# Optimization experiments

Hardware: AMD Instinct MI355X
Metric: run time of the kernel (lower is better)

Reference implementation:

```python
"""Bidirectional hybrid encoder trunk: DEPTH post-norm (DeepNorm) residual layers.

Each layer:
  z = x @ w_in  (one combined input projection, columns partitioned into head groups)
  head group A (8 heads): multi-head latent attention (DeepSeek-V3 style) with low-rank
      compressed q and kv, RMSNorm on the latents, decoupled rotary key shared over heads,
      dense bidirectional softmax attention swept over 128-query blocks.
  head group B (8 channel blocks): Griffin recurrent branch: centred width-4 depthwise
      conv -> bidirectional RG-LRU (separate gates / decay per direction, summed),
      multiplied by a GeLU gate branch.
  y = concat(A, B) @ w_out;  x = LN(alpha * x + y)
  x = LN(alpha * x + relu(x @ w_up)^2 @ w_down)

Inputs: x (BATCH, SEQ, D_MODEL) float32, positions (BATCH, SEQ) int32, per-layer
parameters stacked on a leading DEPTH axis. Output: (BATCH, SEQ, D_MODEL).
"""
import jax
import jax.numpy as jnp
from jax import lax

D_MODEL = 2048
BATCH = 8
SEQ = 4096
DEPTH = 4

ATTN_HEADS = 8
QK_NOPE_DIM = 128
QK_ROPE_DIM = 64
QK_HEAD_DIM = QK_NOPE_DIM + QK_ROPE_DIM
V_HEAD_DIM = 128
Q_LORA_RANK = 512
KV_LORA_RANK = 512
ATTN_WIDTH = ATTN_HEADS * V_HEAD_DIM
ROPE_THETA = 10000.0
Q_BLOCK = 128

LRU_WIDTH = D_MODEL - ATTN_WIDTH
LRU_BLOCKS = 8
LRU_BLOCK_DIM = LRU_WIDTH // LRU_BLOCKS
LRU_C = 8.0
CONV_WIDTH = 4
CONV_LEFT = 2
N_DIRS = 2

D_FF = 4 * D_MODEL

LN_EPS = 1e-5
RMS_EPS = 1e-6
DEEPNORM_ALPHA = (2.0 * DEPTH) ** 0.25
DEEPNORM_BETA = (8.0 * DEPTH) ** -0.25

IN_WIDTH = Q_LORA_RANK + KV_LORA_RANK + QK_ROPE_DIM + 2 * LRU_WIDTH
SPLIT_POINTS = (
    Q_LORA_RANK,
    Q_LORA_RANK + KV_LORA_RANK,
    Q_LORA_RANK + KV_LORA_RANK + QK_ROPE_DIM,
    Q_LORA_RANK + KV_LORA_RANK + QK_ROPE_DIM + LRU_WIDTH,
)


def layer_norm(x, g, b):
    xf = x.astype(jnp.float32)
    mu = jnp.mean(xf, axis=-1, keepdims=True)
    xc = xf - mu
    var = jnp.mean(xc * xc, axis=-1, keepdims=True)
    return (xc * lax.rsqrt(var + LN_EPS) * g.astype(jnp.float32) + b.astype(jnp.float32)).astype(x.dtype)


def rms_norm(x, g):
    xf = x.astype(jnp.float32)
    ms = jnp.mean(xf * xf, axis=-1, keepdims=True)
    return (xf * lax.rsqrt(ms + RMS_EPS) * g.astype(jnp.float32)).astype(x.dtype)


def rope_tables(positions):
    inv_freq = ROPE_THETA ** (-jnp.arange(0, QK_ROPE_DIM, 2, dtype=jnp.float32) / QK_ROPE_DIM)
    ang = positions.astype(jnp.float32)[..., None] * inv_freq
    return jnp.cos(ang), jnp.sin(ang)


def apply_rotary(x, cos, sin):
    xf = x.astype(jnp.float32)
    x1, x2 = jnp.split(xf, 2, axis=-1)
    return jnp.concatenate([x1 * cos - x2 * sin, x2 * cos + x1 * sin], axis=-1).astype(x.dtype)


def mla_heads(c_q, c_kv, k_pe, cos, sin, q_norm_g, kv_norm_g, w_uq, w_ukv):
    B, S, _ = c_q.shape
    q = (rms_norm(c_q, q_norm_g) @ w_uq).reshape(B, S, ATTN_HEADS, QK_HEAD_DIM)
    q_nope, q_pe = jnp.split(q, [QK_NOPE_DIM], axis=-1)
    q_pe = apply_rotary(q_pe, cos[:, :, None, :], sin[:, :, None, :])
    q = jnp.concatenate([q_nope, q_pe], axis=-1)
    kv = (rms_norm(c_kv, kv_norm_g) @ w_ukv).reshape(B, S, ATTN_HEADS, QK_NOPE_DIM + V_HEAD_DIM)
    k_nope, v = jnp.split(kv, [QK_NOPE_DIM], axis=-1)
    k_pe = apply_rotary(k_pe, cos, sin)
    k = jnp.concatenate(
        [k_nope, jnp.broadcast_to(k_pe[:, :, None, :], (B, S, ATTN_HEADS, QK_ROPE_DIM))], axis=-1)
    scale = QK_HEAD_DIM ** -0.5
    n_blk = S // Q_BLOCK
    q_blocks = q.reshape(B, n_blk, Q_BLOCK, ATTN_HEADS, QK_HEAD_DIM).transpose(1, 0, 2, 3, 4)

    def attend_block(qb):
        s = jnp.einsum('bqhd,bkhd->bhqk', qb, k).astype(jnp.float32) * scale
        p = jax.nn.softmax(s, axis=-1).astype(v.dtype)
        return jnp.einsum('bhqk,bkhd->bqhd', p, v)

    o = lax.map(attend_block, q_blocks)
    return o.transpose(1, 0, 2, 3, 4).reshape(B, S, ATTN_WIDTH)


def centred_depthwise_conv(x, w, b):
    S = x.shape[1]
    xp = jnp.pad(x, ((0, 0), (CONV_LEFT, CONV_WIDTH - 1 - CONV_LEFT), (0, 0)))
    y = xp[:, 0:S] * w[0]
    for tap in range(1, CONV_WIDTH):
        y = y + xp[:, tap:tap + S] * w[tap]
    return y + b


def lru_combine(left, right):
    a1, b1 = left
    a2, b2 = right
    return a1 * a2, a2 * b1 + b2


def rg_lru_bidirectional(x, w_a, b_a, w_i, b_i, lam):
    B, S, W = x.shape
    xf = x.astype(jnp.float32)
    xb = xf.reshape(B, S, LRU_BLOCKS, LRU_BLOCK_DIM)
    outs = []
    for d in range(N_DIRS):
        r = jax.nn.sigmoid(jnp.einsum('bshi,hij->bshj', xb, w_a[d].astype(jnp.float32))
                           + b_a[d].astype(jnp.float32)).reshape(B, S, W)
        i = jax.nn.sigmoid(jnp.einsum('bshi,hij->bshj', xb, w_i[d].astype(jnp.float32))
                           + b_i[d].astype(jnp.float32)).reshape(B, S, W)
        log_a = -LRU_C * r * jax.nn.softplus(-lam[d].astype(jnp.float32))
        a = jnp.exp(log_a)
        u = jnp.sqrt(-jnp.expm1(2.0 * log_a)) * (i * xf)
        _, h = lax.associative_scan(lru_combine, (a, u), axis=1, reverse=(d == 1))
        outs.append(h)
    return (outs[0] + outs[1]).astype(x.dtype)


def setup_inputs(seed: int = 0) -> dict:
    key = jax.random.key(seed)
    ks = jax.random.split(key, 28)

    def normal(k, shape, std):
        return jax.random.normal(k, shape, jnp.float32) * std

    x = normal(ks[0], (BATCH, SEQ, D_MODEL), 1.0)
    offs = jax.random.randint(ks[1], (BATCH, 1), 0, SEQ, dtype=jnp.int32)
    positions = (jnp.arange(SEQ, dtype=jnp.int32)[None, :] + offs).astype(jnp.int32)
    ln_in_g = 1.0 + normal(ks[2], (D_MODEL,), 0.01)
    ln_in_b = normal(ks[3], (D_MODEL,), 0.01)

    w_in = normal(ks[4], (DEPTH, D_MODEL, IN_WIDTH), D_MODEL ** -0.5)
    q_norm_g = 1.0 + normal(ks[5], (DEPTH, Q_LORA_RANK), 0.01)
    kv_norm_g = 1.0 + normal(ks[6], (DEPTH, KV_LORA_RANK), 0.01)
    w_uq = normal(ks[7], (DEPTH, Q_LORA_RANK, ATTN_HEADS * QK_HEAD_DIM), Q_LORA_RANK ** -0.5)
    kv_col_scale = jnp.tile(jnp.concatenate([jnp.ones((QK_NOPE_DIM,), jnp.float32),
                                             jnp.full((V_HEAD_DIM,), DEEPNORM_BETA, jnp.float32)]),
                            ATTN_HEADS)
    w_ukv = normal(ks[8], (DEPTH, KV_LORA_RANK, ATTN_HEADS * (QK_NOPE_DIM + V_HEAD_DIM)),
                   KV_LORA_RANK ** -0.5) * kv_col_scale

    conv_w = normal(ks[9], (DEPTH, CONV_WIDTH, LRU_WIDTH), CONV_WIDTH ** -0.5)
    conv_b = normal(ks[10], (DEPTH, LRU_WIDTH), 0.01)
    rg_w_a = normal(ks[11], (DEPTH, N_DIRS, LRU_BLOCKS, LRU_BLOCK_DIM, LRU_BLOCK_DIM), LRU_BLOCK_DIM ** -0.5)
    rg_b_a = normal(ks[12], (DEPTH, N_DIRS, LRU_BLOCKS, LRU_BLOCK_DIM), 0.01)
    rg_w_i = normal(ks[13], (DEPTH, N_DIRS, LRU_BLOCKS, LRU_BLOCK_DIM, LRU_BLOCK_DIM), LRU_BLOCK_DIM ** -0.5)
    rg_b_i = normal(ks[14], (DEPTH, N_DIRS, LRU_BLOCKS, LRU_BLOCK_DIM), 0.01)
    a_c = jax.random.uniform(ks[15], (DEPTH, N_DIRS, LRU_WIDTH), jnp.float32, 0.9, 0.999)
    s = a_c ** (1.0 / LRU_C)
    rg_lambda = jnp.log(s) - jnp.log1p(-s)

    w_out = normal(ks[16], (DEPTH, D_MODEL, D_MODEL), D_MODEL ** -0.5 * DEEPNORM_BETA)
    ln1_g = 1.0 + normal(ks[17], (DEPTH, D_MODEL), 0.01)
    ln1_b = normal(ks[18], (DEPTH, D_MODEL), 0.01)
    w_up = normal(ks[19], (DEPTH, D_MODEL, D_FF), D_MODEL ** -0.5)
    w_down = normal(ks[20], (DEPTH, D_FF, D_MODEL), D_FF ** -0.5 * DEEPNORM_BETA)
    ln2_g = 1.0 + normal(ks[21], (DEPTH, D_MODEL), 0.01)
    ln2_b = normal(ks[22], (DEPTH, D_MODEL), 0.01)
    return {
        'x': x, 'positions': positions, 'ln_in_g': ln_in_g, 'ln_in_b': ln_in_b,
        'w_in': w_in, 'q_norm_g': q_norm_g, 'kv_norm_g': kv_norm_g, 'w_uq': w_uq, 'w_ukv': w_ukv,
        'conv_w': conv_w, 'conv_b': conv_b, 'rg_w_a': rg_w_a, 'rg_b_a': rg_b_a,
        'rg_w_i': rg_w_i, 'rg_b_i': rg_b_i, 'rg_lambda': rg_lambda,
        'w_out': w_out, 'ln1_g': ln1_g, 'ln1_b': ln1_b,
        'w_up': w_up, 'w_down': w_down, 'ln2_g': ln2_g, 'ln2_b': ln2_b,
    }


def reference(x, positions, ln_in_g, ln_in_b, w_in, q_norm_g, kv_norm_g, w_uq, w_ukv,
              conv_w, conv_b, rg_w_a, rg_b_a, rg_w_i, rg_b_i, rg_lambda,
              w_out, ln1_g, ln1_b, w_up, w_down, ln2_g, ln2_b):
    cos, sin = rope_tables(positions)
    h = layer_norm(x, ln_in_g, ln_in_b)
    for l in range(DEPTH):
        z = h @ w_in[l]
        c_q, c_kv, k_pe, x_lru, g_lru = jnp.split(z, SPLIT_POINTS, axis=-1)
        y_attn = mla_heads(c_q, c_kv, k_pe, cos, sin, q_norm_g[l], kv_norm_g[l], w_uq[l], w_ukv[l])
        x_conv = centred_depthwise_conv(x_lru, conv_w[l], conv_b[l])
        y_lru = jax.nn.gelu(g_lru) * rg_lru_bidirectional(
            x_conv, rg_w_a[l], rg_b_a[l], rg_w_i[l], rg_b_i[l], rg_lambda[l])
        y = jnp.concatenate([y_attn, y_lru], axis=-1) @ w_out[l]
        h = layer_norm(DEEPNORM_ALPHA * h + y, ln1_g[l], ln1_b[l])
        f = jnp.square(jax.nn.relu(h @ w_up[l])) @ w_down[l]
        h = layer_norm(DEEPNORM_ALPHA * h + f, ln2_g[l], ln2_b[l])
    return h
```

## Files before the change

kernel.hip:

```cpp
#include <hip/hip_runtime.h>
#include <hip/hip_cooperative_groups.h>
#include <cstdio>
#include <cstdint>
namespace cg = cooperative_groups;

#define LAS __attribute__((address_space(3)))
typedef unsigned short bf16_t;
typedef short bf16x8 __attribute__((ext_vector_type(8)));
typedef short s16x4 __attribute__((ext_vector_type(4)));
typedef float f32x4 __attribute__((ext_vector_type(4)));
typedef float f32x2 __attribute__((ext_vector_type(2)));
typedef float f32x16 __attribute__((ext_vector_type(16)));
typedef unsigned u32x4 __attribute__((ext_vector_type(4)));
typedef unsigned u32x2 __attribute__((ext_vector_type(2)));

constexpr int M_ = 32768, DM = 2048, SEQ = 4096, NBATCH = 8, DEPTH = 4;
constexpr int NIN = 3136, NINP = 3328, DFF = 8192;
constexpr float ALPHA = 1.6817928305074290f;
constexpr float LN_EPS = 1e-5f, RMS_EPS = 1e-6f;
constexpr size_t MiB = 1ull << 20;
constexpr size_t WS_HB = 0;
constexpr size_t WS_W = 128 * MiB;
constexpr size_t W_IN = WS_W, W_UQ = W_IN + (size_t)NINP * 2048 * 2, W_UKV = W_UQ + 1536ull * 512 * 2, W_G = W_UKV + 2048ull * 512 * 2,
                 W_OUT = W_G + 8ull * 512 * 128 * 2, W_UP = W_OUT + 2048ull * 2048 * 2, W_DN = W_UP + 8192ull * 2048 * 2, W_END = W_DN + 8192ull * 2048 * 2;
// ... 260 lines not shown
                    const f32x4 a0 = acc[ai][0][m][0] * r, a1 = acc[ai][0][m][1] * r, b0 = acc[ai][1][m][0] * r, b1 = acc[ai][1][m][1] * r;
                    *(u32x4*)(q + (size_t)row * 1536 + 1024 + head * 64 + 8 * fq) = pack8(a0 * c0[j] - b0 * s0[j], a1 * c1[j] - b1 * s1[j]);
                    *(u32x4*)(q + (size_t)row * 1536 + 1024 + head * 64 + 32 + 8 * fq) = pack8(b0 * c0[j] + a0 * s0[j], b1 * c1[j] + a1 * s1[j]); } }
        }
    }
};
struct EpiKV {
    static constexpr bool PERM = true;
    bf16_t* kv; const float* ssq;
    __device__ __forceinline__ void operator()(Acc& acc, const Unit& u, int wr, int wc, int fr, int fq) const {
        const int row0 = u.pm * 256 + wr * 64 + fr, col0 = u.pn * 256 + wc * 32 + 8 * fq;
        float rs[8]; rows_rstd(ssq + 8, row0, rs);
#pragma unroll
        for (int ai = 0; ai < 2; ++ai)
#pragma unroll
            for (int m = 0; m < 4; ++m) { const int row = row0 + ai * 128 + m * 16; const float r = rs[ai * 4 + m];
#pragma unroll
                for (int bj = 0; bj < 2; ++bj) *(u32x4*)(kv + (size_t)row * 2048 + col0 + bj * 128) = pack8(acc[ai][bj][m][0] * r, acc[ai][bj][m][1] * r); }
    }
};
struct EpiGate {
    static constexpr bool PERM = true;
    unsigned* au; const bf16_t* xc; const float *ba, *bi, *sp;
    __device__ __forceinline__ void operator()(Acc& acc, const Unit& u, int wr, int wc, int fr, int fq) const {
        const int row0 = u.pm * 256 + wr * 64 + fr, d = u.pn, ch0 = u.z * 128 + wc * 32 + 8 * fq;
        unsigned* aud = au + (size_t)d * M_ * 1024;
#pragma unroll
        for (int n = 0; n < 2; ++n) {
            const int ch = ch0 + 4 * n;
            const f32x4 bav = *(const f32x4*)(ba + d * 1024 + ch), biv = *(const f32x4*)(bi + d * 1024 + ch), spv = *(const f32x4*)(sp + d * 1024 + ch) * (-8.0f * 1.4426950408889634f);
            u32x2 xws[8];
#pragma unroll
            for (int k = 0; k < 8; ++k) xws[k] = *(const u32x2*)(xc + (size_t)(row0 + (k >> 2) * 128 + (k & 3) * 16) * 1024 + ch);
#pragma unroll
            for (int ai = 0; ai < 2; ++ai)
#pragma unroll
                for (int m = 0; m < 4; ++m) { const int row = row0 + ai * 128 + m * 16;
                    const u32x2 xw = xws[ai * 4 + m];
                    const float xv[4] = {bf_lo(xw.x), bf_hi(xw.x), bf_lo(xw.y), bf_hi(xw.y)};
                    u32x4 o;
#pragma unroll
                    for (int j = 0; j < 4; ++j) {
                        const float r = sigmoidf_(acc[ai][0][m][n][j] + bav[j]);
                        const float ig = sigmoidf_(acc[ai][1][m][n][j] + biv[j]);
                        const float a = __builtin_amdgcn_exp2f(r * spv[j]);
                        const float oma = 1.0f - a;
                        const float uu = __builtin_amdgcn_sqrtf(oma * (1.0f + a)) * ig * xv[j];
                        o[j] = cvt_pk_bf16(oma, uu); }
                    *(u32x4*)(aud + (size_t)row * 1024 + ch) = o; }
        }
    }
};
#ifndef RES_PF
#define RES_PF 1
#endif
struct EpiRes {
    static constexpr bool PERM = false;
    const float* src; float* out; bf16_t* hb; const fix_t* st_old; const float *g, *b; fix_t* st_new;
    __device__ __forceinline__ void operator()(Acc& acc, const Unit& u, int wr, int wc, int fr, int fq) const {
        const int row0 = u.pm * 256 + wr * 64 + fr, col0 = u.pn * 256 + wc * 32 + 4 * fq;
        f32x4 gv[4], bv[4], P[RES_PF + 1][4]; float mus[8], rss[8];
#pragma unroll
        for (int h = 0; h < 2; ++h) { fix_t r1[4], r2[4];
#pragma unroll
            for (int k = 0; k < 4; ++k) { const int row = row0 + h * 128 + k * 16; r1[k] = st_old[row]; r2[k] = st_old[M_ + row]; }
#pragma unroll
            for (int k = 0; k < 4; ++k) { mus[h * 4 + k] = from_fix(r1[k]) * (1.0f / 2048.0f); rss[h * 4 + k] = __builtin_amdgcn_rsqf(from_fix(r2[k]) * (1.0f / 2048.0f) - mus[h * 4 + k] * mus[h * 4 + k] + LN_EPS); } }
#pragma unroll
        for (int c = 0; c < 4; ++c) { gv[c] = *(const f32x4*)(g + col0 + (c >> 1) * 128 + (c & 1) * 16); bv[c] = *(const f32x4*)(b + col0 + (c >> 1) * 128 + (c & 1) * 16); }
#define RES_LOAD(k) do { const size_t off_ = (size_t)(row0 + ((k) >> 2) * 128 + ((k) & 3) * 16) * 2048 + col0; _Pragma("unroll") for (int c = 0; c < 4; ++c) P[(k) % (RES_PF + 1)][c] = *(const f32x4*)(src + off_ + (c >> 1) * 128 + (c & 1) * 16); } while (0)
#pragma unroll
        for (int k = 0; k < RES_PF; ++k) RES_LOAD(k);
#pragma unroll
        for (int k = 0; k < 8; ++k) {
            if (k + RES_PF < 8) RES_LOAD(k + RES_PF);
            const int ai = k >> 2, m = k & 3; const size_t off = (size_t)(row0 + ai * 128 + m * 16) * 2048 + col0;
            const float mu = mus[k], rs = rss[k];
            float a1 = 0.f, a2 = 0.f;
#pragma unroll
            for (int c = 0; c < 4; ++c) { const int cc = (c >> 1) * 128 + (c & 1) * 16;
                const f32x4 v = ((P[k % (RES_PF + 1)][c] - mu) * rs * gv[c] + bv[c]) * ALPHA + acc[ai][c >> 1][m][c & 1];
                *(f32x4*)(out + off + cc) = v; u32x2 w; w.x = cvt_pk_bf16(v[0], v[1]); w.y = cvt_pk_bf16(v[2], v[3]); *(u32x2*)(hb + off + cc) = w;
                a1 += (v[0] + v[1]) + (v[2] + v[3]); a2 += (v[0] * v[0] + v[1] * v[1]) + (v[2] * v[2] + v[3] * v[3]); }
            a1 = sum_fq(a1); a2 = sum_fq(a2);
            { const int row = row0 + ai * 128 + m * 16; if (fq == 0) fix_add(st_new + row, a1); else if (fq == 1) fix_add(st_new + M_ + row, a2); }
        }
#undef RES_LOAD
    }
};
struct EpiUp {
    static constexpr bool PERM = true;
    bf16_t* f; const fix_t* st; const float *cs, *bw;
    __device__ __forceinline__ void operator()(Acc& acc, const Unit& u, int wr, int wc, int fr, int fq) const {
        const int row0 = u.pm * 256 + wr * 64 + fr, col0 = u.pn * 256 + wc * 32 + 8 * fq;
        ln_correct<true>(acc, st, cs, bw, row0, col0);
#pragma unroll
        for (int ai = 0; ai < 2; ++ai)
#pragma unroll
            for (int m = 0; m < 4; ++m) { const int row = row0 + ai * 128 + m * 16;
#pragma unroll
                for (int bj = 0; bj < 2; ++bj) { f32x4 v0 = acc[ai][bj][m][0], v1 = acc[ai][bj][m][1];
#pragma unroll
                    for (int j = 0; j < 4; ++j) { const float a = fmaxf(v0[j], 0.f), b = fmaxf(v1[j], 0.f); v0[j] = a * a; v1[j] = b * b; }
                    *(u32x4*)(f + (size_t)row * 8192 + col0 + bj * 128) = pack8(v0, v1); } }
    }
};

namespace att {
constexpr int NW = 8, QBLK = 32, KVBLK = 64;
constexpr float SCALE = 0.07216878364870323f;
constexpr float THR = 8.f;
#ifndef ATT_SDEPTH
#define ATT_SDEPTH 1
#endif
constexpr int SDEPTH = ATT_SDEPTH;
constexpr int SHM_V = KVBLK * 128 * 2, SHM_K = KVBLK * 128 * 2, SHM_R = KVBLK * 64 * 2;
constexpr int OFF_V = 0, OFF_K = 2 * SHM_V, OFF_R = OFF_K + 2 * SHM_K, OFF_WS = OFF_R + 2 * SHM_R, OFF_QR = OFF_WS + NW * 64 * 4, SHM_ATTN = OFF_QR + 256 * 128;
#define KSWZ(row, colB) ((row) * 256 + ((colB) ^ (((row) & 7) << 4)))
#define RSWZ(row, colB) ((row) * 128 + ((colB) ^ (((row) & 7) << 4)))
#define SBAR() __builtin_amdgcn_sched_barrier(0)
__device__ __forceinline__ int crow(int r, int hi) { return (r & 3) + 8 * (r >> 2) + 4 * hi; }
__device__ __forceinline__ void partialSM(f32x16& p0, f32x16& p1, float& m_reg, float& mn, float& alpha) {
    constexpr float C = SCALE * 1.4426950408889634f;
    float pmax = p0[0];
#pragma unroll
    for (int r = 1; r < 16; ++r) pmax = fmaxf(pmax, p0[r]);
#pragma unroll
    for (int r = 0; r < 16; ++r) pmax = fmaxf(pmax, p1[r]);
    { auto rr = __builtin_amdgcn_permlane32_swap(__float_as_uint(pmax), __float_as_uint(pmax), false, false);
      pmax = fmaxf(__uint_as_float(rr[0]), __uint_as_float(rr[1])); }
    if (__builtin_expect(__all(pmax - m_reg <= THR / SCALE), 1)) { mn = m_reg; alpha = 1.f; }
    else { mn = fmaxf(m_reg, pmax); alpha = __builtin_amdgcn_exp2f((m_reg - mn) * C); m_reg = mn; }
    const float mnC = -mn * C;
#pragma unroll
    for (int r = 0; r < 16; ++r) p0[r] = fmaf(p0[r], C, mnC);
// ... 90 lines not shown
    constexpr int SE = 0, SO = SDEPTH - 1;
    SLOAD(SE, 0); asm volatile("s_waitcnt vmcnt(0)" ::: "memory"); SWRITE(0, SE); __syncthreads();
    qkt(pA0, pA1, K_lds, R_lds, qr, Qrl, r32, hi); partialSM(pA0, pA1, m_reg, mnA, alA);
    SLOAD(SO, KVBLK); if constexpr (SDEPTH == 2) { if (2 < NT) SLOAD(SE, 2 * KVBLK); }
    SWAIT(); SWRITE(1, SO); __syncthreads();
    for (int j = 1; j + 1 < NT; j += 2) {
        SBAR(); qkt(pB0, pB1, K_lds + SHM_K, R_lds + SHM_R, qr, Qrl, r32, hi);
        finishSM(pA0, pA1, alA, l_reg, pa0, pa1, pa2, pa3); SBAR();
        SLOAD(SO, (j + SDEPTH) * KVBLK); SBAR();
        pv_d0(o, vb0, pa0, pa1, pa2, pa3); partialSM(pB0, pB1, m_reg, mnB, alB);
        __syncthreads(); SWAIT(); SWRITE(0, SE);
        RESC(alB); __syncthreads();
        SBAR(); qkt(pA0, pA1, K_lds, R_lds, qr, Qrl, r32, hi);
        finishSM(pB0, pB1, alB, l_reg, pa0, pa1, pa2, pa3); SBAR();
        if (SDEPTH == 1 || j + 3 < NT) SLOAD(SE, (j + 1 + SDEPTH) * KVBLK); SBAR();
        pv_d0(o, vb0 + (int)SHM_V, pa0, pa1, pa2, pa3); partialSM(pA0, pA1, m_reg, mnA, alA);
        __syncthreads(); SWAIT(); SWRITE(1, SO);
        RESC(alA); __syncthreads();
    }
    SBAR(); qkt(pB0, pB1, K_lds + SHM_K, R_lds + SHM_R, qr, Qrl, r32, hi);
    finishSM(pA0, pA1, alA, l_reg, pa0, pa1, pa2, pa3); SBAR();
    pv_d0(o, vb0, pa0, pa1, pa2, pa3); partialSM(pB0, pB1, m_reg, mnB, alB);
    __syncthreads(); RESC(alB);
    finishSM(pB0, pB1, alB, l_reg, pa0, pa1, pa2, pa3); SBAR();
    pv_d0(o, vb0 + (int)SHM_V, pa0, pa1, pa2, pa3);
    if (hi == 0) li_l[r32] = l_reg; asm volatile("s_waitcnt lgkmcnt(0)" ::: "memory");
    float rli[16];
#pragma unroll
    for (int r = 0; r < 16; ++r) rli[r] = __builtin_amdgcn_rcpf(li_l[crow(r, hi)]);
    bf16_t* Ow = Ob + (size_t)(wid * QBLK) * 2048;
#pragma unroll
    for (int r = 0; r < 16; ++r) { const int orow = crow(r, hi);
#pragma unroll
        for (int d0 = 0; d0 < 4; ++d0) Ow[(size_t)orow * 2048 + d0 * 32 + r32] = (bf16_t)(cvt_pk_bf16(o[d0][r] * rli[r], 0.f) & 0xffffu); }
#undef SLOAD
#undef SWRITE
#undef SWAIT
#undef RESC
}
}

__device__ __forceinline__ void x_pass(const float* src, bf16_t* dstb, fix_t* st) {
    const int tid_ = otid(), lane = tid_ & 63, wave = tid_ >> 6;
    for (int row = blockIdx.x * 8 + wave; row < M_; row += gridDim.x * 8) {
        const float* s = src + (size_t)row * 2048; f32x4 v[8]; float s1 = 0.f, s2 = 0.f;
#pragma unroll
        for (int i = 0; i < 8; ++i) { v[i] = *(const f32x4*)(s + i * 256 + lane * 4); s1 += (v[i][0] + v[i][1]) + (v[i][2] + v[i][3]); s2 += (v[i][0] * v[i][0] + v[i][1] * v[i][1]) + (v[i][2] * v[i][2] + v[i][3] * v[i][3]); }
        s1 = wave_sum(s1, lane); s2 = wave_sum(s2, lane);
        if (lane == 0) { st[row] = to_fix(s1); st[M_ + row] = to_fix(s2); }
#pragma unroll
        for (int i = 0; i < 8; ++i) { u32x2 w; w.x = cvt_pk_bf16(v[i][0], v[i][1]); w.y = cvt_pk_bf16(v[i][2], v[i][3]); *(u32x2*)(dstb + (size_t)row * 2048 + i * 256 + lane * 4) = w; }
    }
}
__device__ __forceinline__ void ln_final(float* out, const fix_t* st, const float* g, const float* b) {
    const int tid = otid();
    for (size_t i = (size_t)blockIdx.x * 512 + tid; i < (size_t)M_ * 512; i += (size_t)gridDim.x * 512) {
        const int row = (int)(i >> 9), c = (int)(i & 511) * 4; float mu, rs; row_ln(st, row, mu, rs);
        const f32x4 P = *(const f32x4*)(out + i * 4), g4 = *(const f32x4*)(g + c), b4 = *(const f32x4*)(b + c);
        *(f32x4*)(out + i * 4) = (P - mu) * rs * g4 + b4;
    }
}
__device__ __forceinline__ int colmap(int mode, int n) {
    if (mode == 0) { if (n < 1024) return n; if (n < 2048) return 1088 + (n - 1024); if (n < 3072) return 2112 + (n - 2048);
        const int t = n - 3072, bj = t >> 7, r = t & 127; return r < 32 ? 1024 + bj * 32 + r : -1; }
    if (mode == 1) { if (n < 1024) return (n >> 7) * 192 + (n & 127);
        const int t = n - 1024, tile = t >> 8, bj = (t >> 7) & 1, wc = (t >> 5) & 3, i = t & 31; return (4 * tile + wc) * 192 + 128 + bj * 32 + i; }
    return n;
}
__device__ __forceinline__ void cvt_tile(const float* W, int ldw, bf16_t* Bt, int ldb, int n0, int k0, int mode, const float* kscale, float* T) {
    const int tid = otid(), n4 = (tid & 31) * 4, kq = tid >> 5, src = colmap(mode, n0 + n4);
    f32x4 v[8];
#pragma unroll
    for (int i = 0; i < 8; ++i) { const int kk = kq + 16 * i; v[i] = *(const f32x4*)(W + (size_t)(k0 + kk) * ldw + (src >= 0 ? src : 0)); }
    float ksc[8];
#pragma unroll
    for (int i = 0; i < 8; ++i) ksc[i] = kscale ? kscale[k0 + kq + 16 * i] : 1.0f;
#pragma unroll
    for (int i = 0; i < 8; ++i) v[i] = v[i] * (src >= 0 ? ksc[i] : 0.0f);
#pragma unroll
    for (int i = 0; i < 8; ++i)
#pragma unroll
        for (int j = 0; j < 4; ++j) T[(n4 + j) * 129 + kq + 16 * i] = v[i][j];
    __syncthreads();
    { const int n2 = tid >> 2, ks = (tid & 3) * 32; const float* t = T + n2 * 129 + ks; bf16_t* dst = Bt + (size_t)(n0 + n2) * ldb + k0 + ks;
#pragma unroll
      for (int i = 0; i < 4; ++i) { u32x4 w; w.x = cvt_pk_bf16(t[i * 8 + 0], t[i * 8 + 1]); w.y = cvt_pk_bf16(t[i * 8 + 2], t[i * 8 + 3]); w.z = cvt_pk_bf16(t[i * 8 + 4], t[i * 8 + 5]); w.w = cvt_pk_bf16(t[i * 8 + 6], t[i * 8 + 7]);
          *(u32x4*)(dst + i * 8) = w; } }
    __syncthreads();
}
constexpr int CT0 = 26 * 16, CT1 = CT0 + 12 * 4, CT2 = CT1 + 16 * 4, CT3 = CT2 + 32, CT4 = CT3 + 16 * 16, CT5 = CT4 + 64 * 16, CT6 = CT5 + 16 * 64;
__device__ __forceinline__ void convert_weights(const Params& p, int l, int t0, int t1, float* T) {
    unsigned char* ws = p.ws;
    const float* ing = l == 0 ? p.in[2] : p.in[21] + (size_t)(l - 1) * 2048;
    for (int t = t0 + blockIdx.x; t < t1; t += gridDim.x) {
        if (t < CT0) { const int nt = t % 26, kt = t / 26; cvt_tile(p.in[4] + (size_t)l * 2048 * NIN, NIN, (bf16_t*)(ws + W_IN), 2048, nt * 128, kt * 128, 0, ing, T); }
        else if (t < CT1) { const int u = t - CT0, nt = u % 12, kt = u / 12; cvt_tile(p.in[7] + (size_t)l * 512 * 1536, 1536, (bf16_t*)(ws + W_UQ), 512, nt * 128, kt * 128, 1, p.in[5] + l * 512, T); }
        else if (t < CT2) { const int u = t - CT1, nt = u % 16, kt = u / 16; cvt_tile(p.in[8] + (size_t)l * 512 * 2048, 2048, (bf16_t*)(ws + W_UKV), 512, nt * 128, kt * 128, 2, p.in[6] + l * 512, T); }
        else if (t < CT3) { const int mat = t - CT2, gate = mat & 1, h = (mat >> 1) & 7, d = mat >> 4;
            cvt_tile((gate ? p.in[13] : p.in[11]) + ((size_t)((l * 2 + d) * 8 + h)) * 128 * 128, 128, (bf16_t*)(ws + W_G) + (size_t)(h * 512 + d * 256 + gate * 128) * 128, 128, 0, 0, 2, nullptr, T); }
        else if (t < CT4) { const int u = t - CT3, nt = u % 16, kt = u / 16; cvt_tile(p.in[16] + (size_t)l * 2048 * 2048, 2048, (bf16_t*)(ws + W_OUT), 2048, nt * 128, kt * 128, 2, nullptr, T); }
        else if (t < CT5) { const int u = t - CT4, nt = u % 64, kt = u / 64; cvt_tile(p.in[19] + (size_t)l * 2048 * 8192, 8192, (bf16_t*)(ws + W_UP), 2048, nt * 128, kt * 128, 2, p.in[17] + (size_t)l * 2048, T); }
        else { const int u = t - CT5, nt = u % 16, kt = u / 16; cvt_tile(p.in[20] + (size_t)l * 8192 * 2048, 2048, (bf16_t*)(ws + W_DN), 8192, nt * 128, kt * 128, 2, nullptr, T); }
    }
}
__device__ __forceinline__ void colsum_pass(const bf16_t* Bt, int N, const float* lg, const float* lb, float* cs, float* bw) {
    const int tid = otid(), lane = tid & 63, wave = tid >> 6;
    float ratio[32];
#pragma unroll
    for (int i = 0; i < 4; ++i)
#pragma unroll
        for (int j = 0; j < 8; ++j) { const int k = i * 512 + lane * 8 + j; ratio[i * 8 + j] = lb[k] * __builtin_amdgcn_rcpf(lg[k]); }
    for (int n = blockIdx.x * 8 + wave; n < N; n += gridDim.x * 8) {
        u32x4 w[4];
#pragma unroll
        for (int i = 0; i < 4; ++i) w[i] = *(const u32x4*)(Bt + (size_t)n * 2048 + i * 512 + lane * 8);
        float c = 0.f, bb = 0.f;
#pragma unroll
        for (int i = 0; i < 4; ++i) { const float v[8] = {bf_lo(w[i].x), bf_hi(w[i].x), bf_lo(w[i].y), bf_hi(w[i].y), bf_lo(w[i].z), bf_hi(w[i].z), bf_lo(w[i].w), bf_hi(w[i].w)};
#pragma unroll
            for (int j = 0; j < 8; ++j) { c += v[j]; bb += v[j] * ratio[i * 8 + j]; } }
        c = wave_sum(c, lane); bb = wave_sum(bb, lane);
        if (lane == 0) { cs[n] = c; bw[n] = bb; }
    }
}
__device__ __forceinline__ void colsum_in(const Params& p, int l) { float* csb = (float*)(p.ws + WS_CSB) + (size_t)l * CSB_L;
    colsum_pass((const bf16_t*)(p.ws + W_IN), NINP, l == 0 ? p.in[2] : p.in[21] + (size_t)(l - 1) * 2048, l == 0 ? p.in[3] : p.in[22] + (size_t)(l - 1) * 2048, csb + CSB_IN, csb + CSB_IN + NINP); }
__device__ __forceinline__ void colsum_up(const Params& p, int l) { float* csb = (float*)(p.ws + WS_CSB) + (size_t)l * CSB_L;
    colsum_pass((const bf16_t*)(p.ws + W_UP), DFF, p.in[17] + (size_t)l * 2048, p.in[18] + (size_t)l * 2048, csb + CSB_UP, csb + CSB_UP + DFF); }
__device__ __forceinline__ void make_tables(const Params& p) {
    const int* pos = (const int*)p.in[1]; float* cosT = (float*)(p.ws + WS_COS); float* sinT = (float*)(p.ws + WS_SIN); float* sp = (float*)(p.ws + WS_SP);
    const int tid = otid();
    for (size_t i = (size_t)blockIdx.x * 512 + tid; i < (size_t)M_ * 32; i += (size_t)gridDim.x * 512) {
        const int row = (int)(i >> 5), k = (int)(i & 31); const float inv = powf(10000.0f, -(float)(2 * k) / 64.0f); const float ang = (float)pos[row] * inv;
        cosT[i] = cosf(ang); sinT[i] = sinf(ang); }
    for (int i = blockIdx.x * 512 + tid; i < DEPTH * 2 * 1024; i += gridDim.x * 512) { const float x = -p.in[15][i];
        sp[i] = fmaxf(x, 0.f) + log1pf(expf(-fabsf(x))); }
}
__device__ __forceinline__ void conv_phase(const Params& p, int l) {
    const bf16_t* xl = (const bf16_t*)(p.ws + WS_XL); bf16_t* xc = (bf16_t*)(p.ws + WS_XC);
    const float* cw = p.in[9] + (size_t)l * 4 * 1024; const float* cb = p.in[10] + (size_t)l * 1024;
    const int tid = otid();
    for (size_t i = (size_t)blockIdx.x * 512 + tid; i < (size_t)M_ * 128; i += (size_t)gridDim.x * 512) {
        const int row = (int)(i >> 7), c0 = (int)(i & 127) * 8, t = row & (SEQ - 1);
        float acc[8];
        { const f32x4 b0 = *(const f32x4*)(cb + c0), b1 = *(const f32x4*)(cb + c0 + 4); acc[0] = b0[0]; acc[1] = b0[1]; acc[2] = b0[2]; acc[3] = b0[3]; acc[4] = b1[0]; acc[5] = b1[1]; acc[6] = b1[2]; acc[7] = b1[3]; }
#pragma unroll
        for (int k = 0; k < 4; ++k) { const int tt = t - 2 + k; if (tt < 0 || tt >= SEQ) continue;
            const u32x4 xw = *(const u32x4*)(xl + (size_t)(row - 2 + k) * 1024 + c0);
            const f32x4 w0 = *(const f32x4*)(cw + k * 1024 + c0), w1 = *(const f32x4*)(cw + k * 1024 + c0 + 4);
            acc[0] += w0[0] * bf_lo(xw.x); acc[1] += w0[1] * bf_hi(xw.x); acc[2] += w0[2] * bf_lo(xw.y); acc[3] += w0[3] * bf_hi(xw.y);
            acc[4] += w1[0] * bf_lo(xw.z); acc[5] += w1[1] * bf_hi(xw.z); acc[6] += w1[2] * bf_lo(xw.w); acc[7] += w1[3] * bf_hi(xw.w); }
        u32x4 o; o.x = cvt_pk_bf16(acc[0], acc[1]); o.y = cvt_pk_bf16(acc[2], acc[3]); o.z = cvt_pk_bf16(acc[4], acc[5]); o.w = cvt_pk_bf16(acc[6], acc[7]);
        *(u32x4*)(xc + (size_t)row * 1024 + c0) = o;
    }
}
__device__ __forceinline__ void scan_local(const Params& p) {
    const unsigned* au = (const unsigned*)(p.ws + WS_AU); f32x4* ph = (f32x4*)(p.ws + WS_PH); const int tid = otid();
    for (int it = blockIdx.x; it < 2 * 8 * 64; it += gridDim.x) {
        const int c = it & 63, b = (it >> 6) & 7, d = it >> 9;
        const u32x2* __restrict__ src = (const u32x2*)(au + (size_t)d * M_ * 1024 + (size_t)(b * SEQ + c * 64) * 1024) + tid;
        float h0 = 0.f, h1 = 0.f, P0 = 1.f, P1 = 1.f;
        const long step = d ? -512 : 512; const u32x2* q = src + (d ? (size_t)63 * 512 : 0);
        u32x2 wa[16], wb[16];
#pragma unroll
        for (int j = 0; j < 16; ++j) wa[j] = q[(long)j * step];
#pragma unroll
        for (int bt = 0; bt < 4; bt += 2) {
#pragma unroll
            for (int j = 0; j < 16; ++j) wb[j] = q[(long)((bt + 1) * 16 + j) * step];
#pragma unroll
            for (int j = 0; j < 16; ++j) { const float a0 = 1.0f - bf_lo(wa[j].x), a1 = 1.0f - bf_lo(wa[j].y); h0 = a0 * h0 + bf_hi(wa[j].x); h1 = a1 * h1 + bf_hi(wa[j].y); P0 *= a0; P1 *= a1; }
            if (bt + 2 < 4) {
#pragma unroll
                for (int j = 0; j < 16; ++j) wa[j] = q[(long)((bt + 2) * 16 + j) * step]; }
#pragma unroll
            for (int j = 0; j < 16; ++j) { const float a0 = 1.0f - bf_lo(wb[j].x), a1 = 1.0f - bf_lo(wb[j].y); h0 = a0 * h0 + bf_hi(wb[j].x); h1 = a1 * h1 + bf_hi(wb[j].y); P0 *= a0; P1 *= a1; }
        }
        ph[(size_t)((d * 8 + b) * 64 + c) * 512 + tid] = (f32x4){P0, h0, P1, h1};
    }
}
__device__ __forceinline__ void scan_apply(const Params& p) {
    const unsigned* au = (const unsigned*)(p.ws + WS_AU); const f32x4* ph = (const f32x4*)(p.ws + WS_PH);
    const bf16_t* gg = (const bf16_t*)(p.ws + WS_GG); bf16_t* ycat = (bf16_t*)(p.ws + WS_YCAT); const int tid = otid();
    for (int it = blockIdx.x; it < 8 * 64; it += gridDim.x) {
        const int c = it & 63, b = it >> 6;
        float Hf0 = 0.f, Hf1 = 0.f, Hb0 = 0.f, Hb1 = 0.f;
        { const f32x4* pf = ph + (size_t)((0 * 8 + b) * 64) * 512 + tid;
          for (int c0 = 0; c0 < c; c0 += 8) { f32x4 e[8];
#pragma unroll
              for (int j = 0; j < 8; ++j) e[j] = pf[(size_t)min(c0 + j, c - 1) * 512];
#pragma unroll
              for (int j = 0; j < 8; ++j) if (c0 + j >= c) e[j] = (f32x4){1.f, 0.f, 1.f, 0.f};
#pragma unroll
              for (int j = 0; j < 8; ++j) { Hf0 = e[j][0] * Hf0 + e[j][1]; Hf1 = e[j][2] * Hf1 + e[j][3]; } }
          const f32x4* pb = ph + (size_t)((1 * 8 + b) * 64) * 512 + tid;
          for (int c0 = 63; c0 > c; c0 -= 8) { f32x4 e[8];
#pragma unroll
              for (int j = 0; j < 8; ++j) e[j] = pb[(size_t)max(c0 - j, c + 1) * 512];
#pragma unroll
              for (int j = 0; j < 8; ++j) if (c0 - j <= c) e[j] = (f32x4){1.f, 0.f, 1.f, 0.f};
#pragma unroll
              for (int j = 0; j < 8; ++j) { Hb0 = e[j][0] * Hb0 + e[j][1]; Hb1 = e[j][2] * Hb1 + e[j][3]; } } }
        const size_t r0 = (size_t)(b * SEQ + c * 64);
        const u32x2* __restrict__ s0 = (const u32x2*)(au + r0 * 1024) + tid; const u32x2* __restrict__ s1 = (const u32x2*)(au + (size_t)M_ * 1024 + r0 * 1024) + tid;
// ... 22 lines not shown
#pragma unroll
              for (int j = 0; j < 8; ++j) { const int t = 63 - ((bt + 1) * 8 + j); wb[j] = s1[(size_t)t * 512]; gb[j] = gp[(size_t)t * 512]; }
#pragma unroll
              for (int j = 0; j < 8; ++j) { const int t = 63 - (bt * 8 + j); Hb0 = (1.0f - bf_lo(wa[j].x)) * Hb0 + bf_hi(wa[j].x); Hb1 = (1.0f - bf_lo(wa[j].y)) * Hb1 + bf_hi(wa[j].y);
                  yp[(size_t)t * 1024] = cvt_pk_bf16(bf_lo(ga[j]) * (hf0[t] + Hb0), bf_hi(ga[j]) * (hf1[t] + Hb1)); }
              if (bt + 2 < 8) {
#pragma unroll
                  for (int j = 0; j < 8; ++j) { const int t = 63 - ((bt + 2) * 8 + j); wa[j] = s1[(size_t)t * 512]; ga[j] = gp[(size_t)t * 512]; } }
#pragma unroll
              for (int j = 0; j < 8; ++j) { const int t = 63 - ((bt + 1) * 8 + j); Hb0 = (1.0f - bf_lo(wb[j].x)) * Hb0 + bf_hi(wb[j].x); Hb1 = (1.0f - bf_lo(wb[j].y)) * Hb1 + bf_hi(wb[j].y);
                  yp[(size_t)t * 1024] = cvt_pk_bf16(bf_lo(gb[j]) * (hf0[t] + Hb0), bf_hi(gb[j]) * (hf1[t] + Hb1)); }
          } }
    }
}

__device__ __forceinline__ void grid_bar(unsigned* ctr, unsigned epoch) {
    asm volatile("s_waitcnt vmcnt(0) lgkmcnt(0)" ::: "memory");
    __syncthreads();
    if (otid() == 0) {
        __builtin_amdgcn_fence(__ATOMIC_RELEASE, "agent");
        asm volatile("s_waitcnt vmcnt(0)" ::: "memory");
        __hip_atomic_fetch_add(ctr, 1u, __ATOMIC_RELAXED, __HIP_MEMORY_SCOPE_AGENT);
        const unsigned target = (epoch + 1u) * gridDim.x;
        while (__hip_atomic_load(ctr, __ATOMIC_RELAXED, __HIP_MEMORY_SCOPE_AGENT) < target) __builtin_amdgcn_s_sleep(1);
        __builtin_amdgcn_fence(__ATOMIC_ACQUIRE, "agent");
        asm volatile("s_waitcnt vmcnt(0)" ::: "memory");
    }
    __syncthreads();
}
__global__ void __launch_bounds__(512, 2) mega_fwd(Params p) {
    extern __shared__ __attribute__((aligned(16))) unsigned char lds[];
    cg::grid_group grid = cg::this_grid();
    unsigned char* ws = p.ws;
    LAS unsigned char* ldsl = (LAS unsigned char*)lds;
    bf16_t* hb = (bf16_t*)(ws + WS_HB);
    const float* cosT = (const float*)(ws + WS_COS); const float* sinT = (const float*)(ws + WS_SIN);

    unsigned* bar_ctr = (unsigned*)(ws + WS_BAR);
    fix_t* stats0 = (fix_t*)(ws + WS_ST);
#define stats stats0
    { const int tid = otid();
      for (size_t i = (size_t)blockIdx.x * 512 + tid; i < (size_t)8 * 2 * M_; i += (size_t)gridDim.x * 512) stats[(size_t)2 * M_ + i] = 0ull;
    }
    make_tables(p);
    x_pass(p.in[0], hb, stats);
    grid.sync();
    convert_weights(p, 0, 0, CT6, (float*)lds);
    grid_bar(bar_ctr, 0u);
    colsum_in(p, 0); colsum_up(p, 0);
    grid_bar(bar_ctr, 1u);

#pragma unroll 1
    for (int l = 0; l < DEPTH; ++l) {
        const float* csb = (const float*)(ws + WS_CSB) + (size_t)l * CSB_L;
        fix_t* st0 = (fix_t*)(ws + WS_ST) + (size_t)(2 * l) * 2 * M_; fix_t* st1 = st0 + 2 * M_; fix_t* st2 = st1 + 2 * M_;
        if (l > 0) { colsum_up(p, l); convert_weights(p, l, CT5, CT6, (float*)lds); }
        { pg8::Order S = pg8::make_order(hb, 2048, ws + W_IN, 2048, M_, NINP, 2048);
          EpiIn E{(bf16_t*)(ws + WS_CQ), (bf16_t*)(ws + WS_CKV), (bf16_t*)(ws + WS_XL), (bf16_t*)(ws + WS_GG), (bf16_t*)(ws + WS_KPE), (float*)(ws + WS_SSQ), cosT, sinT, st0, csb + CSB_IN, csb + CSB_IN + NINP};
          pg8::gemm_phase(ldsl, S, E); }
        grid_bar(bar_ctr, 2u + 8u * (unsigned)l + 0u);
        conv_phase(p, l);
        { pg8::Order S = pg8::make_order(ws + WS_CQ, 512, ws + W_UQ, 512, M_, 1536, 512);
          EpiQ E{(bf16_t*)(ws + WS_Q), (const float*)(ws + WS_SSQ), cosT, sinT};
          pg8::gemm_phase(ldsl, S, E); }
        { pg8::Order S = pg8::make_order(ws + WS_CKV, 512, ws + W_UKV, 512, M_, 2048, 512);
          EpiKV E{(bf16_t*)(ws + WS_KV), (const float*)(ws + WS_SSQ)};
          pg8::gemm_phase(ldsl, S, E); }
        grid_bar(bar_ctr, 2u + 8u * (unsigned)l + 1u);
        {
            const bf16_t* Q = (const bf16_t*)(ws + WS_Q); const bf16_t* KV = (const bf16_t*)(ws + WS_KV); const bf16_t* KPE = (const bf16_t*)(ws + WS_KPE); bf16_t* ycat = (bf16_t*)(ws + WS_YCAT);
            const int G = gridDim.x, bx = blockIdx.x;
            for (int L = bx; L < 1024; L += G) {
                int pair, qb;
                if (G == 256) { const int i = L >> 8, c = L & 255, xcd = c & 7, j = c >> 3; pair = i * 16 + xcd * 2 + (j >> 4); qb = j & 15; } else { pair = L >> 4; qb = L & 15; }
                const int b = pair >> 3, h = pair & 7; const size_t row0 = (size_t)b * SEQ + (size_t)qb * 256;
                __syncthreads();
                att::attn_unit(Q + row0 * 1536 + h * 128, Q + row0 * 1536 + 1024 + h * 64, KV + (size_t)b * SEQ * 2048 + h * 256, KPE + (size_t)b * SEQ * 64, ycat + row0 * 2048 + h * 128, SEQ, (char*)lds);
            }
            __syncthreads();
        }
        { pg8::Order S = pg8::make_order(ws + WS_XC, 1024, ws + W_G, 128, M_, 512, 128);
          S.nZ = 8; S.a_z = 128 * 2; S.b_z = (size_t)512 * 128 * 2;
          EpiGate E{(unsigned*)(ws + WS_AU), (const bf16_t*)(ws + WS_XC), p.in[12] + (size_t)l * 2048, p.in[14] + (size_t)l * 2048, (const float*)(ws + WS_SP) + (size_t)l * 2048};
          pg8::gemm_phase(ldsl, S, E); }
        grid_bar(bar_ctr, 2u + 8u * (unsigned)l + 2u);
        scan_local(p);
        if (l + 1 < DEPTH) { __syncthreads(); convert_weights(p, l + 1, 0, CT3, (float*)lds); }
        grid_bar(bar_ctr, 2u + 8u * (unsigned)l + 3u);
        if (l + 1 < DEPTH) colsum_in(p, l + 1);
        scan_apply(p);
        grid_bar(bar_ctr, 2u + 8u * (unsigned)l + 4u);
        { pg8::Order S = pg8::make_order(ws + WS_YCAT, 2048, ws + W_OUT, 2048, M_, 2048, 2048);
          EpiRes E{l == 0 ? p.in[0] : p.out, p.out, hb, st0, l == 0 ? p.in[2] : p.in[21] + (size_t)(l - 1) * 2048, l == 0 ? p.in[3] : p.in[22] + (size_t)(l - 1) * 2048, st1};
          pg8::gemm_phase(ldsl, S, E); }
        grid_bar(bar_ctr, 2u + 8u * (unsigned)l + 5u);
        if (l + 1 < DEPTH) { convert_weights(p, l + 1, CT3, CT4, (float*)lds); }
        { pg8::Order S = pg8::make_order(hb, 2048, ws + W_UP, 2048, M_, DFF, 2048);
          EpiUp E{(bf16_t*)(ws + WS_F), st1, csb + CSB_UP, csb + CSB_UP + DFF}; pg8::gemm_phase(ldsl, S, E); }
        grid_bar(bar_ctr, 2u + 8u * (unsigned)l + 6u);
        if (l + 1 < DEPTH) { convert_weights(p, l + 1, CT4, CT5, (float*)lds); }
        { pg8::Order S = pg8::make_order(ws + WS_F, 8192, ws + W_DN, 8192, M_, 2048, 8192);
          EpiRes E{p.out, p.out, hb, st1, p.in[17] + (size_t)l * 2048, p.in[18] + (size_t)l * 2048, st2};
          pg8::gemm_phase(ldsl, S, E); }
        grid_bar(bar_ctr, 2u + 8u * (unsigned)l + 7u);
    }
    ln_final(p.out, (const fix_t*)(p.ws + WS_ST) + (size_t)(2 * DEPTH) * 2 * M_, p.in[21] + (size_t)(DEPTH - 1) * 2048, p.in[22] + (size_t)(DEPTH - 1) * 2048);
}

extern "C" void kernel_launch(void* const* d_in, const int* in_sizes, int n_in, void* d_out, int out_size, void* d_ws, size_t ws_size, hipStream_t stream) {
    constexpr int LDS_BYTES = pg8::STAGE_BYTES;
    static int grid_blocks = 0;
    if (grid_blocks == 0) {
        if (n_in != 23 || in_sizes[0] != M_ * DM || out_size != M_ * DM || ws_size < WS_END) {
            fprintf(stderr, "kernel_launch: shape mismatch (n_in %d, in0 %d, out %d, ws %zu, need %zu)\n", n_in, n_in > 0 ? in_sizes[0] : -1, out_size, ws_size, (size_t)WS_END); grid_blocks = -1; return; }
        int dev = 0, cus = 0, per_cu = 0;
        hipGetDevice(&dev); hipDeviceGetAttribute(&cus, hipDeviceAttributeMultiprocessorCount, dev);
        if (hipFuncSetAttribute((const void*)mega_fwd, hipFuncAttributeMaxDynamicSharedMemorySize, LDS_BYTES) != hipSuccess) { fprintf(stderr, "kernel_launch: hipFuncSetAttribute failed\n"); grid_blocks = -1; return; }
        if (hipOccupancyMaxActiveBlocksPerMultiprocessor(&per_cu, (const void*)mega_fwd, 512, LDS_BYTES) != hipSuccess || per_cu < 1) { fprintf(stderr, "kernel_launch: occupancy query says %d\n", per_cu); per_cu = 1; }
        (void)hipGetLastError();
        grid_blocks = cus * 1;
    }
    if (grid_blocks < 0) return;
    Params p{};
    for (int i = 0; i < 23; ++i) p.in[i] = (const float*)d_in[i];
    p.out = (float*)d_out; p.ws = (unsigned char*)d_ws;
    (void)hipMemsetAsync((char*)d_ws + WS_BAR, 0, 256, stream);
    void* args[] = {&p};
    hipError_t e = hipLaunchCooperativeKernel((const void*)mega_fwd, dim3(grid_blocks), dim3(512), args, LDS_BYTES, stream);
    if (e != hipSuccess) fprintf(stderr, "kernel_launch: cooperative launch failed: %s (grid %d)\n", hipGetErrorString(e), grid_blocks);
}
```

Before: 16.67 ms.

## Keep residual stream in bf16 and drop fp32 residual round-trips

The residual epilogues now read the previous hidden state from the bf16 buffer `hb` and write only bf16, instead of reading and writing an fp32 copy in the output buffer. The final LayerNorm reads `hb` and writes fp32 output once. This removes a large amount of fp32 memory traffic per GEMM epilogue, at the cost of carrying the residual in bf16, which loses precision across layers. Smaller changes ride along: deeper residual prefetch (`RES_PF` raised to 2), a branch-free conv phase that issues all loads up front, and an address-space hint on the workspace pointer.

```diff
diff --git a/kernel.hip b/kernel.hip
--- a/kernel.hip
+++ b/kernel.hip
@@ -336,25 +336,25 @@
     }
 };
 #ifndef RES_PF
-#define RES_PF 1
+#define RES_PF 2
 #endif
 struct EpiRes {
     static constexpr bool PERM = false;
-    const float* src; float* out; bf16_t* hb; const fix_t* st_old; const float *g, *b; fix_t* st_new;
+    bf16_t* hb; const fix_t* st_old; const float *g, *b; fix_t* st_new;
     __device__ __forceinline__ void operator()(Acc& acc, const Unit& u, int wr, int wc, int fr, int fq) const {
         const int row0 = u.pm * 256 + wr * 64 + fr, col0 = u.pn * 256 + wc * 32 + 4 * fq;
-        f32x4 gv[4], bv[4], P[RES_PF + 1][4]; float mus[8], rss[8];
+        f32x4 gv[4], bv[4]; u32x2 P[RES_PF + 1][4]; float mus[8], rss[8];
+#define RES_LOAD(k) do { const size_t off_ = (size_t)(row0 + ((k) >> 2) * 128 + ((k) & 3) * 16) * 2048 + col0; _Pragma("unroll") for (int c = 0; c < 4; ++c) P[(k) % (RES_PF + 1)][c] = *(const u32x2*)(hb + off_ + (c >> 1) * 128 + (c & 1) * 16); } while (0)
+#pragma unroll
+        for (int k = 0; k < RES_PF; ++k) RES_LOAD(k);
+#pragma unroll
+        for (int c = 0; c < 4; ++c) { gv[c] = *(const f32x4*)(g + col0 + (c >> 1) * 128 + (c & 1) * 16); bv[c] = *(const f32x4*)(b + col0 + (c >> 1) * 128 + (c & 1) * 16); }
 #pragma unroll
         for (int h = 0; h < 2; ++h) { fix_t r1[4], r2[4];
 #pragma unroll
             for (int k = 0; k < 4; ++k) { const int row = row0 + h * 128 + k * 16; r1[k] = st_old[row]; r2[k] = st_old[M_ + row]; }
 #pragma unroll
             for (int k = 0; k < 4; ++k) { mus[h * 4 + k] = from_fix(r1[k]) * (1.0f / 2048.0f); rss[h * 4 + k] = __builtin_amdgcn_rsqf(from_fix(r2[k]) * (1.0f / 2048.0f) - mus[h * 4 + k] * mus[h * 4 + k] + LN_EPS); } }
-#pragma unroll
-        for (int c = 0; c < 4; ++c) { gv[c] = *(const f32x4*)(g + col0 + (c >> 1) * 128 + (c & 1) * 16); bv[c] = *(const f32x4*)(b + col0 + (c >> 1) * 128 + (c & 1) * 16); }
-#define RES_LOAD(k) do { const size_t off_ = (size_t)(row0 + ((k) >> 2) * 128 + ((k) & 3) * 16) * 2048 + col0; _Pragma("unroll") for (int c = 0; c < 4; ++c) P[(k) % (RES_PF + 1)][c] = *(const f32x4*)(src + off_ + (c >> 1) * 128 + (c & 1) * 16); } while (0)
-#pragma unroll
-        for (int k = 0; k < RES_PF; ++k) RES_LOAD(k);
 #pragma unroll
         for (int k = 0; k < 8; ++k) {
             if (k + RES_PF < 8) RES_LOAD(k + RES_PF);
@@ -362,9 +362,10 @@
             const float mu = mus[k], rs = rss[k];
             float a1 = 0.f, a2 = 0.f;
 #pragma unroll
-            for (int c = 0; c < 4; ++c) { const int cc = (c >> 1) * 128 + (c & 1) * 16;
-                const f32x4 v = ((P[k % (RES_PF + 1)][c] - mu) * rs * gv[c] + bv[c]) * ALPHA + acc[ai][c >> 1][m][c & 1];
-                *(f32x4*)(out + off + cc) = v; u32x2 w; w.x = cvt_pk_bf16(v[0], v[1]); w.y = cvt_pk_bf16(v[2], v[3]); *(u32x2*)(hb + off + cc) = w;
+            for (int c = 0; c < 4; ++c) { const int cc = (c >> 1) * 128 + (c & 1) * 16; const u32x2 pw = P[k % (RES_PF + 1)][c];
+                const f32x4 Pf = {bf_lo(pw.x), bf_hi(pw.x), bf_lo(pw.y), bf_hi(pw.y)};
+                const f32x4 v = ((Pf - mu) * rs * gv[c] + bv[c]) * ALPHA + acc[ai][c >> 1][m][c & 1];
+                u32x2 w; w.x = cvt_pk_bf16(v[0], v[1]); w.y = cvt_pk_bf16(v[2], v[3]); *(u32x2*)(hb + off + cc) = w;
                 a1 += (v[0] + v[1]) + (v[2] + v[3]); a2 += (v[0] * v[0] + v[1] * v[1]) + (v[2] * v[2] + v[3] * v[3]); }
             a1 = sum_fq(a1); a2 = sum_fq(a2);
             { const int row = row0 + ai * 128 + m * 16; if (fq == 0) fix_add(st_new + row, a1); else if (fq == 1) fix_add(st_new + M_ + row, a2); }
@@ -561,11 +562,11 @@
         for (int i = 0; i < 8; ++i) { u32x2 w; w.x = cvt_pk_bf16(v[i][0], v[i][1]); w.y = cvt_pk_bf16(v[i][2], v[i][3]); *(u32x2*)(dstb + (size_t)row * 2048 + i * 256 + lane * 4) = w; }
     }
 }
-__device__ __forceinline__ void ln_final(float* out, const fix_t* st, const float* g, const float* b) {
+__device__ __forceinline__ void ln_final(float* out, const bf16_t* hb, const fix_t* st, const float* g, const float* b) {
     const int tid = otid();
     for (size_t i = (size_t)blockIdx.x * 512 + tid; i < (size_t)M_ * 512; i += (size_t)gridDim.x * 512) {
         const int row = (int)(i >> 9), c = (int)(i & 511) * 4; float mu, rs; row_ln(st, row, mu, rs);
-        const f32x4 P = *(const f32x4*)(out + i * 4), g4 = *(const f32x4*)(g + c), b4 = *(const f32x4*)(b + c);
+        const u32x2 pw = *(const u32x2*)(hb + i * 4); const f32x4 P = {bf_lo(pw.x), bf_hi(pw.x), bf_lo(pw.y), bf_hi(pw.y)}, g4 = *(const f32x4*)(g + c), b4 = *(const f32x4*)(b + c);
         *(f32x4*)(out + i * 4) = (P - mu) * rs * g4 + b4;
     }
 }
@@ -646,19 +647,23 @@
         sp[i] = fmaxf(x, 0.f) + log1pf(expf(-fabsf(x))); }
 }
 __device__ __forceinline__ void conv_phase(const Params& p, int l) {
-    const bf16_t* xl = (const bf16_t*)(p.ws + WS_XL); bf16_t* xc = (bf16_t*)(p.ws + WS_XC);
+    const bf16_t* __restrict__ xl = (const bf16_t*)(p.ws + WS_XL); bf16_t* __restrict__ xc = (bf16_t*)(p.ws + WS_XC);
     const float* cw = p.in[9] + (size_t)l * 4 * 1024; const float* cb = p.in[10] + (size_t)l * 1024;
     const int tid = otid();
     for (size_t i = (size_t)blockIdx.x * 512 + tid; i < (size_t)M_ * 128; i += (size_t)gridDim.x * 512) {
         const int row = (int)(i >> 7), c0 = (int)(i & 127) * 8, t = row & (SEQ - 1);
-        float acc[8];
-        { const f32x4 b0 = *(const f32x4*)(cb + c0), b1 = *(const f32x4*)(cb + c0 + 4); acc[0] = b0[0]; acc[1] = b0[1]; acc[2] = b0[2]; acc[3] = b0[3]; acc[4] = b1[0]; acc[5] = b1[1]; acc[6] = b1[2]; acc[7] = b1[3]; }
-#pragma unroll
-        for (int k = 0; k < 4; ++k) { const int tt = t - 2 + k; if (tt < 0 || tt >= SEQ) continue;
-            const u32x4 xw = *(const u32x4*)(xl + (size_t)(row - 2 + k) * 1024 + c0);
-            const f32x4 w0 = *(const f32x4*)(cw + k * 1024 + c0), w1 = *(const f32x4*)(cw + k * 1024 + c0 + 4);
-            acc[0] += w0[0] * bf_lo(xw.x); acc[1] += w0[1] * bf_hi(xw.x); acc[2] += w0[2] * bf_lo(xw.y); acc[3] += w0[3] * bf_hi(xw.y);
-            acc[4] += w1[0] * bf_lo(xw.z); acc[5] += w1[1] * bf_hi(xw.z); acc[6] += w1[2] * bf_lo(xw.w); acc[7] += w1[3] * bf_hi(xw.w); }
+        u32x4 xw[4]; f32x4 w0[4], w1[4];
+#pragma unroll
+        for (int k = 0; k < 4; ++k) { const int tt = t - 2 + k; const bool ok = (tt >= 0) && (tt < SEQ); const int rr = ok ? row - 2 + k : row;
+            xw[k] = *(const u32x4*)(xl + (size_t)rr * 1024 + c0);
+            w0[k] = *(const f32x4*)(cw + k * 1024 + c0); w1[k] = *(const f32x4*)(cw + k * 1024 + c0 + 4);
+            if (!ok) { w0[k] = (f32x4){0.f, 0.f, 0.f, 0.f}; w1[k] = (f32x4){0.f, 0.f, 0.f, 0.f}; } }
+        const f32x4 b0 = *(const f32x4*)(cb + c0), b1 = *(const f32x4*)(cb + c0 + 4);
+        float acc[8] = {b0[0], b0[1], b0[2], b0[3], b1[0], b1[1], b1[2], b1[3]};
+#pragma unroll
+        for (int k = 0; k < 4; ++k) {
+            acc[0] += w0[k][0] * bf_lo(xw[k].x); acc[1] += w0[k][1] * bf_hi(xw[k].x); acc[2] += w0[k][2] * bf_lo(xw[k].y); acc[3] += w0[k][3] * bf_hi(xw[k].y);
+            acc[4] += w1[k][0] * bf_lo(xw[k].z); acc[5] += w1[k][1] * bf_hi(xw[k].z); acc[6] += w1[k][2] * bf_lo(xw[k].w); acc[7] += w1[k][3] * bf_hi(xw[k].w); }
         u32x4 o; o.x = cvt_pk_bf16(acc[0], acc[1]); o.y = cvt_pk_bf16(acc[2], acc[3]); o.z = cvt_pk_bf16(acc[4], acc[5]); o.w = cvt_pk_bf16(acc[6], acc[7]);
         *(u32x4*)(xc + (size_t)row * 1024 + c0) = o;
     }
@@ -787,6 +792,7 @@
 
 #pragma unroll 1
     for (int l = 0; l < DEPTH; ++l) {
+        { typedef __attribute__((address_space(1))) unsigned char gu8; uintptr_t w_ = (uintptr_t)p.ws; asm volatile("" : "+s"(w_)); ws = (unsigned char*)(gu8*)w_; }
         const float* csb = (const float*)(ws + WS_CSB) + (size_t)l * CSB_L;
         fix_t* st0 = (fix_t*)(ws + WS_ST) + (size_t)(2 * l) * 2 * M_; fix_t* st1 = st0 + 2 * M_; fix_t* st2 = st1 + 2 * M_;
         if (l > 0) { colsum_up(p, l); convert_weights(p, l, CT5, CT6, (float*)lds); }
@@ -826,7 +832,7 @@
         scan_apply(p);
         grid_bar(bar_ctr, 2u + 8u * (unsigned)l + 4u);
         { pg8::Order S = pg8::make_order(ws + WS_YCAT, 2048, ws + W_OUT, 2048, M_, 2048, 2048);
-          EpiRes E{l == 0 ? p.in[0] : p.out, p.out, hb, st0, l == 0 ? p.in[2] : p.in[21] + (size_t)(l - 1) * 2048, l == 0 ? p.in[3] : p.in[22] + (size_t)(l - 1) * 2048, st1};
+          EpiRes E{hb, st0, l == 0 ? p.in[2] : p.in[21] + (size_t)(l - 1) * 2048, l == 0 ? p.in[3] : p.in[22] + (size_t)(l - 1) * 2048, st1};
           pg8::gemm_phase(ldsl, S, E); }
         grid_bar(bar_ctr, 2u + 8u * (unsigned)l + 5u);
         if (l + 1 < DEPTH) { convert_weights(p, l + 1, CT3, CT4, (float*)lds); }
@@ -835,11 +841,11 @@
         grid_bar(bar_ctr, 2u + 8u * (unsigned)l + 6u);
         if (l + 1 < DEPTH) { convert_weights(p, l + 1, CT4, CT5, (float*)lds); }
         { pg8::Order S = pg8::make_order(ws + WS_F, 8192, ws + W_DN, 8192, M_, 2048, 8192);
-          EpiRes E{p.out, p.out, hb, st1, p.in[17] + (size_t)l * 2048, p.in[18] + (size_t)l * 2048, st2};
+          EpiRes E{hb, st1, p.in[17] + (size_t)l * 2048, p.in[18] + (size_t)l * 2048, st2};
           pg8::gemm_phase(ldsl, S, E); }
         grid_bar(bar_ctr, 2u + 8u * (unsigned)l + 7u);
     }
-    ln_final(p.out, (const fix_t*)(p.ws + WS_ST) + (size_t)(2 * DEPTH) * 2 * M_, p.in[21] + (size_t)(DEPTH - 1) * 2048, p.in[22] + (size_t)(DEPTH - 1) * 2048);
+    ln_final(p.out, (const bf16_t*)(p.ws + WS_HB), (const fix_t*)(p.ws + WS_ST) + (size_t)(2 * DEPTH) * 2 * M_, p.in[21] + (size_t)(DEPTH - 1) * 2048, p.in[22] + (size_t)(DEPTH - 1) * 2048);
 }
 
 extern "C" void kernel_launch(void* const* d_in, const int* in_sizes, int n_in, void* d_out, int out_size, void* d_ws, size_t ws_size, hipStream_t stream) {
```

Result: faster. 16.28 ms (-2.3%).
